# Performance work log

Hardware: AMD Instinct MI355X
Metric: run time of the kernel (lower is better)

## Reference

```python
"""One layer of a hybrid bidirectional encoder trunk with three parallel gated branches, applied to two request groups with the same parameter arrays.

Inputs:
  x_prompt   (BATCH, SEQ, D_MODEL)          mem_prompt (BATCH, N_MEM, D_MODEL)
  x_sample   (DEC_BATCH, DEC_SEQ, D_MODEL)  mem_sample (DEC_BATCH, N_MEM, D_MODEL)
  followed by the shared weights.
Outputs: (y_prompt (BATCH, SEQ, D_MODEL), y_sample (DEC_BATCH, DEC_SEQ, D_MODEL))

Layer: h = RMSNorm_pre(x); a single combined input projection of h gives every branch its input and its SiLU gate,
plus per-branch merge-gate logits. Branches: (A) multi-scale centred pooling mixer, (B) GQA self-attention with
per-head q/k RMSNorm and 2-D axial rotary positions, (C) 4-head cross-attention into memory tokens.
Each branch output * silu(gate) -> its own projection to D_MODEL; merged by per-channel sigmoid gates; one output
projection; RMSNorm_post; residual add.
"""
import jax, jax.numpy as jnp
from jax import lax
import numpy as np

D_MODEL = 1024
BATCH = 2
SEQ = 8192
DEPTH = 1
DEC_BATCH = 16
DEC_SEQ = 4096

GRID_W = 64
N_MEM = 256
EPS = 1e-6
POOL_GROUPS = 4
POOL_GROUP_DIM = D_MODEL // 8
POOL_WIDTH = POOL_GROUPS * POOL_GROUP_DIM
POOL_WINDOWS = (2, 4, 8, 16)
N_HEADS = 8
N_KV_HEADS = 2
HEAD_DIM = 64
ATTN_WIDTH = N_HEADS * HEAD_DIM
KV_WIDTH = N_KV_HEADS * HEAD_DIM
AXIS_DIM = HEAD_DIM // 2
ROPE_THETA = 10000.0
Q_BLOCK = 128
N_X_HEADS = 4
X_HEAD_DIM = D_MODEL // 8
X_WIDTH = N_X_HEADS * X_HEAD_DIM
N_BRANCH = 3
BRANCH_WIDTH = 512
IN_WIDTHS = (POOL_WIDTH, POOL_WIDTH, ATTN_WIDTH, KV_WIDTH, KV_WIDTH, ATTN_WIDTH, X_WIDTH, X_WIDTH, N_BRANCH * D_MODEL)
IN_DIM = 2 * POOL_WIDTH + 2 * ATTN_WIDTH + 2 * KV_WIDTH + 2 * X_WIDTH + N_BRANCH * D_MODEL


def rms_norm(x, g):
    xf = x.astype(jnp.float32)
    y = xf * lax.rsqrt(jnp.mean(xf * xf, axis=-1, keepdims=True) + EPS)
    return (y * g.astype(jnp.float32)).astype(x.dtype)


def axial_rope_tables(L):
    rows = L // GRID_W
    row = jnp.repeat(jnp.arange(rows, dtype=jnp.float32), GRID_W)
    col = jnp.tile(jnp.arange(GRID_W, dtype=jnp.float32), rows)
    inv = ROPE_THETA ** (-jnp.arange(0, AXIS_DIM, 2, dtype=jnp.float32) / AXIS_DIM)
    ang = jnp.concatenate([row[:, None] * inv, col[:, None] * inv], axis=-1)
    return jnp.cos(ang), jnp.sin(ang)


def apply_rope(x, cos, sin):
    B, L, H, D = x.shape
    xf = x.astype(jnp.float32).reshape(B, L, H, D // 2, 2)
    x0, x1 = xf[..., 0], xf[..., 1]
    c = cos[None, :, None, :]
    s = sin[None, :, None, :]
    out = jnp.stack([x0 * c - x1 * s, x0 * s + x1 * c], axis=-1)
    return out.reshape(B, L, H, D).astype(x.dtype)


def multiscale_pool(u, w_pool, pool_scale):
    B, L, _ = u.shape
    uf = u.astype(jnp.float32).reshape(B, L, POOL_GROUPS, POOL_GROUP_DIM)
    cs = jnp.concatenate([jnp.zeros((B, 1, POOL_GROUPS, POOL_GROUP_DIM), jnp.float32),
                          jnp.cumsum(uf, axis=1)], axis=1)
    t = jnp.arange(L, dtype=jnp.int32)
    pooled = []
    for g, w in enumerate(POOL_WINDOWS):
        lo = jnp.clip(t - w // 2, 0, L)
        hi = jnp.clip(t + (w - 1 - w // 2) + 1, 0, L)
        csg = cs[:, :, g]
        ssum = jnp.take(csg, hi, axis=1) - jnp.take(csg, lo, axis=1)
        cnt = (hi - lo).astype(jnp.float32)
        pooled.append(ssum / cnt[None, :, None])
    pooled = jnp.stack(pooled, axis=2)
    mixed = (pooled - uf).astype(u.dtype)
    out = jnp.einsum('blgc,gcd->blgd', mixed, w_pool).reshape(B, L, POOL_WIDTH)
    return out * pool_scale


def self_attention(q, k, v):
    B, L = q.shape[:2]
    G = N_HEADS // N_KV_HEADS
    nb = L // Q_BLOCK
    qb = q.reshape(B, nb, Q_BLOCK, N_KV_HEADS, G, HEAD_DIM).transpose(1, 0, 2, 3, 4, 5)
    scale = HEAD_DIM ** -0.5

    def one_block(qblk):
        s = jnp.einsum('bqkgd,bskd->bkgqs', qblk, k).astype(jnp.float32) * scale
        p = jax.nn.softmax(s, axis=-1).astype(v.dtype)
        return jnp.einsum('bkgqs,bskd->bqkgd', p, v)

    o = lax.map(one_block, qb)
    return o.transpose(1, 0, 2, 3, 4, 5).reshape(B, L, ATTN_WIDTH)


def cross_attention(xq, mem_n, w_mem_kv):
    B, L, _ = xq.shape
    M = mem_n.shape[1]
    kv = mem_n @ w_mem_kv
    mk = kv[..., :X_WIDTH].reshape(B, M, N_X_HEADS, X_HEAD_DIM)
    mv = kv[..., X_WIDTH:].reshape(B, M, N_X_HEADS, X_HEAD_DIM)
    q = xq.reshape(B, L, N_X_HEADS, X_HEAD_DIM)
    s = jnp.einsum('blhd,bmhd->bhlm', q, mk).astype(jnp.float32) * (X_HEAD_DIM ** -0.5)
    p = jax.nn.softmax(s, axis=-1).astype(mv.dtype)
    return jnp.einsum('bhlm,bmhd->blhd', p, mv).reshape(B, L, X_WIDTH)


def encoder_layer(x, mem, ln_pre, ln_post, ln_mem, w_in, b_merge, q_norm, k_norm,
                  w_pool, pool_scale, w_mem_kv, w_branch, w_out):
    B, L, _ = x.shape
    h = rms_norm(x, ln_pre)
    z = h @ w_in
    split_at = np.cumsum(IN_WIDTHS)[:-1].tolist()
    (pool_in, pool_gate, q, k, v, attn_gate, xq, x_gate, merge_logits) = jnp.split(z, split_at, axis=-1)

    pool_out = multiscale_pool(pool_in, w_pool, pool_scale)

    cos, sin = axial_rope_tables(L)
    q = apply_rope(rms_norm(q.reshape(B, L, N_HEADS, HEAD_DIM), q_norm), cos, sin)
    k = apply_rope(rms_norm(k.reshape(B, L, N_KV_HEADS, HEAD_DIM), k_norm), cos, sin)
    attn_out = self_attention(q, k, v.reshape(B, L, N_KV_HEADS, HEAD_DIM))

    cross_out = cross_attention(xq, rms_norm(mem, ln_mem), w_mem_kv)

    branches = (pool_out * jax.nn.silu(pool_gate),
                attn_out * jax.nn.silu(attn_gate),
                cross_out * jax.nn.silu(x_gate))
    gates = jax.nn.sigmoid(merge_logits.reshape(B, L, N_BRANCH, D_MODEL) + b_merge)
    merged = jnp.zeros_like(x)
    for n in range(N_BRANCH):
        merged = merged + gates[:, :, n] * (branches[n] @ w_branch[n])

    y = rms_norm(merged @ w_out, ln_post)
    return x + y


def setup_inputs(seed: int = 0) -> dict:
    key = jax.random.key(seed)
    ks = jax.random.split(key, 20)
    f32 = jnp.float32
    nrm = lambda k, shape, s: (jax.random.normal(k, shape, f32) * s).astype(f32)
    return {
        "x_prompt": nrm(ks[0], (BATCH, SEQ, D_MODEL), 1.0),
        "x_sample": nrm(ks[1], (DEC_BATCH, DEC_SEQ, D_MODEL), 1.0),
        "mem_prompt": nrm(ks[2], (BATCH, N_MEM, D_MODEL), 1.0),
        "mem_sample": nrm(ks[3], (DEC_BATCH, N_MEM, D_MODEL), 1.0),
        "ln_pre": 1.0 + nrm(ks[4], (D_MODEL,), 0.02),
        "ln_post": 1.0 + nrm(ks[5], (D_MODEL,), 0.02),
        "ln_mem": 1.0 + nrm(ks[6], (D_MODEL,), 0.02),
        "w_in": nrm(ks[7], (D_MODEL, IN_DIM), D_MODEL ** -0.5),
        "b_merge": nrm(ks[8], (N_BRANCH, D_MODEL), 0.01),
        "q_norm": 1.0 + nrm(ks[9], (HEAD_DIM,), 0.02),
        "k_norm": 1.0 + nrm(ks[10], (HEAD_DIM,), 0.02),
        "w_pool": nrm(ks[11], (POOL_GROUPS, POOL_GROUP_DIM, POOL_GROUP_DIM), POOL_GROUP_DIM ** -0.5),
        "pool_scale": 1.0 + nrm(ks[12], (POOL_WIDTH,), 0.1),
        "w_mem_kv": nrm(ks[13], (D_MODEL, 2 * X_WIDTH), D_MODEL ** -0.5),
        "w_branch": nrm(ks[14], (N_BRANCH, BRANCH_WIDTH, D_MODEL), BRANCH_WIDTH ** -0.5),
        "w_out": nrm(ks[15], (D_MODEL, D_MODEL), D_MODEL ** -0.5),
    }


def reference(x_prompt, x_sample, mem_prompt, mem_sample, ln_pre, ln_post, ln_mem, w_in, b_merge,
              q_norm, k_norm, w_pool, pool_scale, w_mem_kv, w_branch, w_out):
    y_prompt = x_prompt
    y_sample = x_sample
    for _ in range(DEPTH):
        y_prompt = encoder_layer(y_prompt, mem_prompt, ln_pre, ln_post, ln_mem, w_in, b_merge, q_norm, k_norm,
                                 w_pool, pool_scale, w_mem_kv, w_branch, w_out)
        y_sample = encoder_layer(y_sample, mem_sample, ln_pre, ln_post, ln_mem, w_in, b_merge, q_norm, k_norm,
                                 w_pool, pool_scale, w_mem_kv, w_branch, w_out)
    return (y_prompt, y_sample)
```

## Files before the change

### kernel.hip

```cpp
#include <hip/hip_runtime.h>
#include <hip/hip_cooperative_groups.h>
#include <cstdio>
#include <cstdint>
#include <cmath>
#include <hip/hip_bf16.h>
namespace cg = cooperative_groups;
#ifndef DUP_MASK
#define DUP_MASK 0
#endif

#define LAS __attribute__((address_space(3)))
typedef unsigned short bf16_t;
typedef short bf16x8 __attribute__((ext_vector_type(8)));
typedef short s16x4 __attribute__((ext_vector_type(4)));
typedef float f32x4 __attribute__((ext_vector_type(4)));
typedef float f32x16 __attribute__((ext_vector_type(16)));
typedef unsigned u32x4 __attribute__((ext_vector_type(4)));
typedef unsigned u32x2 __attribute__((ext_vector_type(2)));
typedef float f32x2_t __attribute__((ext_vector_type(2)));
typedef __bf16 bf16x2_t __attribute__((ext_vector_type(2)));

constexpr int DM = 1024;
constexpr int T_P = 2 * 8192, T_S = 16 * 4096, T = T_P + T_S;
constexpr int L_P = 8192, L_S = 4096;
// ... 385 lines not shown
  #undef DMA_V
  #undef CMASK
  #undef START
  #undef RESC
  #undef ROT
}
constexpr int ATTN_LDS_BYTES=LDS_BYTES;
#undef SBAR
#undef WAIT_BAR
}

__device__ __forceinline__ unsigned xb_ld(unsigned* p)              { return __hip_atomic_load(p, __ATOMIC_RELAXED, __HIP_MEMORY_SCOPE_AGENT); }
__device__ __forceinline__ unsigned xb_add(unsigned* p, unsigned v) { return __hip_atomic_fetch_add(p, v, __ATOMIC_RELAXED, __HIP_MEMORY_SCOPE_AGENT); }
#define XB_TMO      128
#define XB_XCNT(j)  (256  + 64 * (j))
#define XB_XSUB(j)  (1280 + 64 * (j))
#define XB_XGEN(j)  (2304 + 64 * (j))
#define XB_TOP      3328
#define XB_TOPGEN   3392
#define XCD_BAR_WORDS 3456
#define XB_SPIN_CAP (1u << 18)

__device__ __forceinline__ unsigned xb_xcc_id() { return (unsigned)__builtin_amdgcn_s_getreg((3 << 11) | 20) & 0xFu; }
#define XB_SPIN(cond, bar) do { unsigned _sp = 0; while (cond) { __builtin_amdgcn_s_sleep(1); \
    if ((++_sp & 255u) == 0u) { if (xb_ld(&(bar)[XB_TMO])) break; if (_sp > XB_SPIN_CAP) { atomicAdd(&(bar)[XB_TMO], 1u); break; } } } } while (0)

struct XcdBarrier {
    unsigned* bar; unsigned x;
    volatile LAS unsigned* st;
};

__device__ __forceinline__ XcdBarrier xcd_barrier_post(unsigned* bar, volatile LAS unsigned* st) {
    XcdBarrier b; b.bar = bar; b.x = xb_xcc_id(); b.st = st;
    if (threadIdx.x == 0) (void)xb_add(&bar[XB_XCNT(b.x)], 1u);
    return b;
}
__device__ __forceinline__ void xcd_barrier_complete(unsigned* bar, unsigned x, unsigned& nloc, unsigned& nx) {
    const unsigned G = gridDim.x * gridDim.y * gridDim.z;
    unsigned sum, cnt, mine, sp = 0u;
    for (;;) {
        sum = 0u; cnt = 0u; mine = 0u;
#pragma unroll
        for (unsigned j = 0; j < 16; ++j) { const unsigned c = xb_ld(&bar[XB_XCNT(j)]); sum += c; cnt += (c > 0u) ? 1u : 0u; mine = (j == x) ? c : mine; }
        if (sum == G) break;
        __builtin_amdgcn_s_sleep(1);
        if ((++sp & 255u) == 0u) { if (xb_ld(&bar[XB_TMO])) break; if (sp > XB_SPIN_CAP) { atomicAdd(&bar[XB_TMO], 1u); break; } }
    }
    nloc = mine > 0u ? mine : 1u; nx = cnt > 0u ? cnt : 1u;
}

__device__ __forceinline__ void xcd_barrier(const XcdBarrier& b) {
    asm volatile("s_waitcnt vmcnt(0)" ::: "memory");
    __syncthreads();
    if (threadIdx.x == 0) {
        unsigned* bar = b.bar;
        __builtin_amdgcn_s_waitcnt(0);
        unsigned nloc = b.st[0], nx = b.st[1];
        if (nloc == 0u) { xcd_barrier_complete(bar, b.x, nloc, nx); b.st[0] = nloc; b.st[1] = nx; }
        const unsigned old = xb_add(&bar[XB_XSUB(b.x)], 1u);
        const unsigned gen = old / nloc;
        if (old + 1u == (gen + 1u) * nloc) {
            __builtin_amdgcn_fence(__ATOMIC_RELEASE, "agent");
            asm volatile("s_waitcnt vmcnt(0)" ::: "memory");
            const unsigned og = xb_add(&bar[XB_TOP], 1u);
            const unsigned tg = og / nx;
            if (og + 1u == (tg + 1u) * nx) xb_add(&bar[XB_TOPGEN], 1u);
            else XB_SPIN(xb_ld(&bar[XB_TOPGEN]) == tg, bar);
            __builtin_amdgcn_fence(__ATOMIC_ACQUIRE, "agent");
            xb_add(&bar[XB_XGEN(b.x)], 1u);
            asm volatile("s_waitcnt vmcnt(0)" ::: "memory");
        } else {
            XB_SPIN(xb_ld(&bar[XB_XGEN(b.x)]) == gen, bar);
            __builtin_amdgcn_fence(__ATOMIC_ACQUIRE, "agent");
            asm volatile("s_waitcnt vmcnt(0)" ::: "memory");
        }
    }
    __syncthreads();
}

using pg8::Unit;
typedef f32x4 AccT[2][2][4][2];

struct EpiStore {
    const float* pscale;
    __device__ __forceinline__ void operator()(const AccT& acc, const Unit& u, int wr, int wc, int fr, int fq) const {
        asm volatile("" : "+v"(fr), "+v"(fq));
        bf16_t* base = (bf16_t*)u.O; const int ldc = u.ldc, kind = u.kind; const float sc = u.sc;
#pragma unroll
        for (int ai = 0; ai < 2; ++ai)
#pragma unroll
            for (int m = 0; m < 4; ++m) {
                bf16_t* rowp = base + (size_t)(ai * 128 + wr * 64 + m * 16 + fr) * ldc + wc * 32 + 8 * fq;
#pragma unroll
                for (int bj = 0; bj < 2; ++bj) {
                    f32x4 v0 = acc[ai][bj][m][0], v1 = acc[ai][bj][m][1];
                    if (kind == 1) {
#pragma unroll
                        for (int e = 0; e < 4; ++e) { v0[e] = siluf_(v0[e]); v1[e] = siluf_(v1[e]); }
                    } else if (kind == 2) { v0 = v0 * sc; v1 = v1 * sc; }
                    u32x4 w; w.x = pk2(v0[0], v0[1]); w.y = pk2(v0[2], v0[3]); w.z = pk2(v1[0], v1[1]); w.w = pk2(v1[2], v1[3]);
                    *(u32x4*)(rowp + bj * 128) = w;
                }
            }
    }
};
struct EpiGate {
    const float* bmerge; char* scr;
    __device__ __forceinline__ void operator()(const AccT& acc, const Unit& u, int wr, int wc, int fr, int fq) const {
        asm volatile("" : "+v"(fr), "+v"(fq));
        int tid = threadIdx.x; const int n = u.aux; asm volatile("" : "+v"(tid));
        u32x4* gst = (u32x4*)scr;
        if (u.kind == 0) {
            const float* bp = bmerge + n * 1024 + u.c0 + wc * 32 + 8 * fq;
            f32x4 bb[2][2];
#pragma unroll
            for (int bj = 0; bj < 2; ++bj) { bb[bj][0] = *(const f32x4*)(bp + bj * 128); bb[bj][1] = *(const f32x4*)(bp + bj * 128 + 4); }
#pragma unroll
            for (int bj = 0; bj < 2; ++bj) {
#pragma unroll
                for (int ai = 0; ai < 2; ++ai)
#pragma unroll
                    for (int m = 0; m < 4; ++m) {
                        const f32x4 v0 = (acc[ai][bj][m][0] + bb[bj][0]) * (-LOG2E), v1 = (acc[ai][bj][m][1] + bb[bj][1]) * (-LOG2E);
                        u32x4 w; w.x = pk2(__builtin_amdgcn_exp2f(v0[0]), __builtin_amdgcn_exp2f(v0[1])); w.y = pk2(__builtin_amdgcn_exp2f(v0[2]), __builtin_amdgcn_exp2f(v0[3]));
                        w.z = pk2(__builtin_amdgcn_exp2f(v1[0]), __builtin_amdgcn_exp2f(v1[1])); w.w = pk2(__builtin_amdgcn_exp2f(v1[2]), __builtin_amdgcn_exp2f(v1[3]));
                        gst[((ai * 2 + bj) * 4 + m) * 512 + tid] = w;
                    }
                asm volatile("" ::: "memory");
            }
        } else {
            bf16_t* base = (bf16_t*)u.O;
            u32x4* mst = (u32x4*)(scr + 131072);
#pragma unroll
            for (int ai = 0; ai < 2; ++ai) {
                u32x4 g[8], pm[8];
#pragma unroll
                for (int e = 0; e < 8; ++e) { const int si = (ai * 2 + (e & 1)) * 4 + (e >> 1); g[e] = gst[si * 512 + tid]; if (n > 0) pm[e] = mst[si * 512 + tid]; }
#pragma unroll
                for (int e = 0; e < 8; ++e) {
                    const int bj = e & 1, m = e >> 1, si = (ai * 2 + bj) * 4 + m;
                    f32x4 v0 = acc[ai][bj][m][0], v1 = acc[ai][bj][m][1];
#define GSIG(x_) fast_rcp(1.0f + (x_))
                    v0[0] *= GSIG(bflo(g[e].x)); v0[1] *= GSIG(bfhi(g[e].x)); v0[2] *= GSIG(bflo(g[e].y)); v0[3] *= GSIG(bfhi(g[e].y));
                    v1[0] *= GSIG(bflo(g[e].z)); v1[1] *= GSIG(bfhi(g[e].z)); v1[2] *= GSIG(bflo(g[e].w)); v1[3] *= GSIG(bfhi(g[e].w));
#undef GSIG
                    if (n > 0) { v0[0] += bflo(pm[e].x); v0[1] += bfhi(pm[e].x); v0[2] += bflo(pm[e].y); v0[3] += bfhi(pm[e].y);
                                 v1[0] += bflo(pm[e].z); v1[1] += bfhi(pm[e].z); v1[2] += bflo(pm[e].w); v1[3] += bfhi(pm[e].w); }
                    u32x4 w; w.x = pk2(v0[0], v0[1]); w.y = pk2(v0[2], v0[3]); w.z = pk2(v1[0], v1[1]); w.w = pk2(v1[2], v1[3]);
                    if (n < 2) mst[si * 512 + tid] = w;
                    else *(u32x4*)(base + (size_t)(ai * 128 + wr * 64 + m * 16 + fr) * 1024 + wc * 32 + 8 * fq + bj * 128) = w;
                }
                asm volatile("" ::: "memory");
            }
        }
    }
};
struct EpiOut {
    float* ss; unsigned* cnt; const float* xp; const float* xs; const float* gpost; float* out;
    __device__ __forceinline__ void operator()(const AccT& acc, const Unit& u, int wr, int wc, int fr, int fq) const {
        asm volatile("" : "+v"(fr), "+v"(fq));
        const int pm = u.r0 >> 8;
        const float* xb = (u.r0 < T_P) ? xp + (size_t)u.r0 * DM : xs + (size_t)(u.r0 - T_P) * DM;
        float* ob = out + (size_t)u.r0 * DM;
        const int colb = u.c0 + wc * 32 + 8 * fq;
        f32x4 gg[2][2], xv[4][2][2];
#pragma unroll
        for (int bj = 0; bj < 2; ++bj) { gg[bj][0] = *(const f32x4*)(gpost + colb + bj * 128); gg[bj][1] = *(const f32x4*)(gpost + colb + bj * 128 + 4); }
#pragma unroll
        for (int m = 0; m < 4; ++m) { const int row = wr * 64 + m * 16 + fr;
#pragma unroll
            for (int bj = 0; bj < 2; ++bj) { const size_t off = (size_t)row * DM + colb + bj * 128; xv[m][bj][0] = *(const f32x4*)(xb + off); xv[m][bj][1] = *(const f32x4*)(xb + off + 4); } }
#pragma unroll
        for (int ai = 0; ai < 2; ++ai)
#pragma unroll
            for (int m = 0; m < 4; ++m) {
                float s = 0.f;
#pragma unroll
                for (int bj = 0; bj < 2; ++bj) {
                    const f32x4 v0 = acc[ai][bj][m][0], v1 = acc[ai][bj][m][1];
                    s += (v0[0] * v0[0] + v0[1] * v0[1]) + (v0[2] * v0[2] + v0[3] * v0[3]) + (v1[0] * v1[0] + v1[1] * v1[1]) + (v1[2] * v1[2] + v1[3] * v1[3]);
                }
                s += __shfl_xor(s, 16); s += __shfl_xor(s, 32);
                if (fq == 0) __hip_atomic_fetch_add(ss + u.r0 + ai * 128 + wr * 64 + m * 16 + fr, s, __ATOMIC_RELAXED, __HIP_MEMORY_SCOPE_AGENT);
            }
        asm volatile("s_waitcnt vmcnt(0)" ::: "memory");
        __builtin_amdgcn_s_barrier();
        if (threadIdx.x == 0) __hip_atomic_fetch_add(cnt + pm, 1u, __ATOMIC_RELAXED, __HIP_MEMORY_SCOPE_AGENT);
        { unsigned sp = 0;
          while ((unsigned)__builtin_amdgcn_readfirstlane(__hip_atomic_load(cnt + pm, __ATOMIC_RELAXED, __HIP_MEMORY_SCOPE_AGENT)) < 4u && sp < (1u << 22)) { __builtin_amdgcn_s_sleep(2); ++sp; } }
        asm volatile("" ::: "memory");
        float sv[2][4];
#pragma unroll
        for (int ai = 0; ai < 2; ++ai)
#pragma unroll
            for (int m = 0; m < 4; ++m) sv[ai][m] = __hip_atomic_load(ss + u.r0 + ai * 128 + wr * 64 + m * 16 + fr, __ATOMIC_RELAXED, __HIP_MEMORY_SCOPE_AGENT);
#pragma unroll
        for (int ai = 0; ai < 2; ++ai) {
            if (ai == 1) {
#pragma unroll
                for (int m = 0; m < 4; ++m) { const int row = 128 + wr * 64 + m * 16 + fr;
#pragma unroll
                    for (int bj = 0; bj < 2; ++bj) { const size_t off = (size_t)row * DM + colb + bj * 128; xv[m][bj][0] = *(const f32x4*)(xb + off); xv[m][bj][1] = *(const f32x4*)(xb + off + 4); } }
            }
#pragma unroll
            for (int m = 0; m < 4; ++m) { const int row = ai * 128 + wr * 64 + m * 16 + fr;
                const float rinv = 1.0f / sqrtf(sv[ai][m] * (1.f / 1024.f) + EPS);
#pragma unroll
                for (int bj = 0; bj < 2; ++bj) { const size_t off = (size_t)row * DM + colb + bj * 128;
                    *(f32x4*)(ob + off) = xv[m][bj][0] + acc[ai][bj][m][0] * rinv * gg[bj][0];
                    *(f32x4*)(ob + off + 4) = xv[m][bj][1] + acc[ai][bj][m][1] * rinv * gg[bj][1]; } }
            asm volatile("" ::: "memory");
        }
    }
};

struct Ptrs {
    unsigned char* ws;
    __device__ __forceinline__ char* at(size_t off) const { return (char*)ws + off; }
};
struct SchedP1 {
    Ptrs P; int G, c;
    __device__ __forceinline__ bool next(int i, Unit& u) const {
        const int L = i * G + c; constexpr int N1 = 320 * 13, N2 = 18 * 4;
        if (L >= N1 + N2) return false;
        u.nt = 16; u.aux = 0; u.sc = 1.f;
        if (L < N1) {
            int pm, pn; pg8::tile_order(L, 320, 13, pm, pn);
            u.A = P.at(WS_XN) + (size_t)pm * 256 * 2048; u.B = P.at(WS_WIN) + (size_t)pn * 256 * 2048; u.r0 = pm * 256;
            size_t dst; int col, ldc = 1024, kind = 0;
            if (pn < 2) { dst = WS_ZA; col = pn * 256; }
            else if (pn < 4) { dst = WS_ZA; col = 512 + (pn - 2) * 256; kind = 1; }
            else if (pn < 6) { dst = WS_ZB; col = (pn - 4) * 256; }
            else if (pn == 6) { dst = WS_ZD; col = 0; ldc = 256; }
            else if (pn < 9) { dst = WS_ZB; col = 512 + (pn - 7) * 256; kind = 1; }
            else if (pn < 11) { dst = WS_ZC; col = (pn - 9) * 256; kind = 2; u.sc = C2_CROSS; }
            else { dst = WS_ZC; col = 512 + (pn - 11) * 256; kind = 1; }
            u.kind = kind; u.ldc = ldc; u.c0 = col; u.O = P.at(dst) + ((size_t)pm * 256 * ldc + col) * 2;
        } else {
            const int l = L - N1, pm = l >> 2, pn = l & 3;
            u.A = P.at(WS_MEMN) + (size_t)pm * 256 * 2048; u.B = P.at(WS_WMKV) + (size_t)pn * 256 * 2048; u.r0 = pm * 256; u.c0 = pn * 256;
            u.kind = 0; u.ldc = 1024; u.O = P.at(WS_MKV) + ((size_t)pm * 256 * 1024 + pn * 256) * 2;
        }
        return true;
    }
};
struct SchedMerge {
    Ptrs P; int G, c;
    __device__ __forceinline__ bool next(int i, Unit& u) const {
        const int ti = i / 6, sub = i - ti * 6; const int L = ti * G + c; if (L >= 1280) return false;
        int pm, pn; pg8::tile_order(L, 320, 4, pm, pn);
        const int n = sub >> 1; u.aux = n; u.r0 = pm * 256; u.c0 = pn * 256; u.ldc = 1024; u.sc = 1.f;
        u.O = P.at(WS_ZA) + ((size_t)pm * 256 * 1024 + pn * 256) * 2;
        if ((sub & 1) == 0) { u.kind = 0; u.nt = 16; u.A = P.at(WS_XN) + (size_t)pm * 256 * 2048; u.B = P.at(WS_WIN) + (size_t)(ZW + n * 1024 + pn * 256) * 2048; }
        else { u.kind = 1; u.nt = 8;
            u.A = P.at(n == 0 ? WS_MIX : (n == 1 ? WS_ZB : WS_ZC)) + (size_t)pm * 256 * 2048;
            u.B = P.at(n < 2 ? WS_WB01 : WS_WB2P) + ((size_t)pn * 256 * 1024 + (n == 1 ? 512 : 0)) * 2; }
        return true;
    }
};
struct SchedOut {
    Ptrs P; int G, c;
    __device__ __forceinline__ bool next(int i, Unit& u) const {
        const int L = i * G + c; if (L >= 1280) return false;
        int pm, pn; pg8::tile_order(L, 320, 4, pm, pn);
        u.A = P.at(WS_ZA) + (size_t)pm * 256 * 2048; u.B = P.at(WS_WOUT) + (size_t)pn * 256 * 2048;
        u.nt = 16; u.kind = 0; u.r0 = pm * 256; u.c0 = pn * 256; u.aux = 0; u.ldc = 1024; u.sc = 1.f;
        u.O = P.at(WS_XN) + ((size_t)pm * 256 * 1024 + pn * 256) * 2;
        return true;
    }
};

__device__ __forceinline__ void cross_attn_phase(bf16_t* ZC, const bf16_t* MKV, LAS unsigned char* lds, int vcu, int G) {
    constexpr int D = 128, KPL = 136, VPL = 260;
    const int tid = threadIdx.x, lane = tid & 63, r32 = lane & 31, hi = lane >> 5; const int wid = __builtin_amdgcn_readfirstlane(tid >> 6);
    LAS bf16_t* Ks = (LAS bf16_t*)lds;
    LAS bf16_t* Vt = (LAS bf16_t*)(lds + 256 * KPL * 2);
    LAS float* wsf = (LAS float*)(lds + 256 * KPL * 2 + D * VPL * 2) + wid * 32;
    const int i_lo = (int)((long)vcu * 1280 / G), i_hi = (int)((long)(vcu + 1) * 1280 / G);
    int loaded = -1;
    for (int I = i_lo; I < i_hi; ++I) {
        int bh, qt, row0;
        if (I < 256) { bh = I >> 5; qt = I & 31; row0 = (bh >> 2) * L_P + qt * 256; }
        else { const int J = I - 256; bh = 8 + (J >> 4); qt = J & 15; row0 = T_P + ((bh >> 2) - 2) * L_S + qt * 256; }
        const int b = bh >> 2, h = bh & 3;
        if (bh != loaded) {
            __syncthreads();
            const bf16_t* Kg = MKV + (size_t)b * NMEM * 1024 + h * 128; const bf16_t* Vg = Kg + 512;
#pragma unroll
            for (int c = 0; c < 8; ++c) { const int idx = tid + c * 512, key = idx >> 4, ch = idx & 15;
                const u32x4 kv = *(const u32x4*)(Kg + (size_t)key * 1024 + ch * 8), vv = *(const u32x4*)(Vg + (size_t)key * 1024 + ch * 8);
                *(LAS u32x4*)(Ks + key * KPL + ch * 8) = kv;
                const unsigned w[4] = {vv.x, vv.y, vv.z, vv.w};
#pragma unroll
                for (int j = 0; j < 4; ++j) { Vt[(ch * 8 + 2 * j) * VPL + key] = (bf16_t)(w[j] & 0xffffu); Vt[(ch * 8 + 2 * j + 1) * VPL + key] = (bf16_t)(w[j] >> 16); } }
            __syncthreads();
            loaded = bh;
        }
        bf16_t* Q = ZC + (size_t)(row0 + wid * 32) * 1024 + h * 128;
        bf16x8 qf[D / 16];
#pragma unroll
        for (int d0 = 0; d0 < D / 16; ++d0) qf[d0] = *(const bf16x8*)(Q + (size_t)r32 * 1024 + d0 * 16 + hi * 8);
        f32x16 o[D / 32];
#pragma unroll
        for (int dt = 0; dt < D / 32; ++dt)
#pragma unroll
            for (int r = 0; r < 16; ++r) o[dt][r] = 0.f;
        float m_run = -1e30f, l_run = 0.f;
#pragma unroll 1
        for (int kt = 0; kt < 4; ++kt) {
            f32x16 s0, s1;
#pragma unroll
            for (int r = 0; r < 16; ++r) { s0[r] = 0.f; s1[r] = 0.f; }
#pragma unroll
            for (int d0 = 0; d0 < D / 16; ++d0) {
                const bf16x8 a0 = *(const LAS bf16x8*)(Ks + (kt * 64 + r32) * KPL + d0 * 16 + hi * 8);
                const bf16x8 a1 = *(const LAS bf16x8*)(Ks + (kt * 64 + 32 + r32) * KPL + d0 * 16 + hi * 8);
// ... 94 lines not shown
        w.x = pk2(va[j].x * ia * gg.x, va[j].y * ia * gg.y); w.y = pk2(va[j].z * ia * gg.z, va[j].w * ia * gg.w); pa[64 * j] = w;
        w.x = pk2(vb[j].x * ib * gg.x, vb[j].y * ib * gg.y); w.y = pk2(vb[j].z * ib * gg.z, vb[j].w * ib * gg.w); pb[64 * j] = w; }
}

__device__ __forceinline__ void rms_row4_to_bf16(const float* x0, const float* x1, const float* x2, const float* x3, const float* g, bf16_t* o0, bf16_t* o1, bf16_t* o2, bf16_t* o3, int lane) {
    const f32x4* r[4] = {(const f32x4*)x0 + lane, (const f32x4*)x1 + lane, (const f32x4*)x2 + lane, (const f32x4*)x3 + lane}; const f32x4* gr = (const f32x4*)g + lane;
    u32x2* po[4] = {(u32x2*)o0 + lane, (u32x2*)o1 + lane, (u32x2*)o2 + lane, (u32x2*)o3 + lane};
    f32x4 v[4][4]; float sq[4] = {0.f, 0.f, 0.f, 0.f};
#pragma unroll
    for (int q = 0; q < 4; ++q)
#pragma unroll
        for (int j = 0; j < 4; ++j) v[q][j] = __builtin_nontemporal_load(r[q] + 64 * j);
#pragma unroll
    for (int q = 0; q < 4; ++q)
#pragma unroll
        for (int j = 0; j < 4; ++j) sq[q] += (v[q][j].x * v[q][j].x + v[q][j].y * v[q][j].y) + (v[q][j].z * v[q][j].z + v[q][j].w * v[q][j].w);
#pragma unroll
    for (int o = 1; o < 64; o <<= 1) { sq[0] += __shfl_xor(sq[0], o); sq[1] += __shfl_xor(sq[1], o); sq[2] += __shfl_xor(sq[2], o); sq[3] += __shfl_xor(sq[3], o); }
#pragma unroll
    for (int j = 0; j < 4; ++j) { const f32x4 gg = gr[64 * j];
#pragma unroll
        for (int q = 0; q < 4; ++q) { const float iv = 1.0f / sqrtf(sq[q] * (1.f / 1024.f) + EPS); u32x2 w;
            w.x = pk2(v[q][j].x * iv * gg.x, v[q][j].y * iv * gg.y); w.y = pk2(v[q][j].z * iv * gg.z, v[q][j].w * iv * gg.w); po[q][64 * j] = w; } }
}

struct Args { const float* in[16]; float* out; unsigned char* ws; };

__global__ void __launch_bounds__(512) fwd_megakernel(Args args) {
    extern __shared__ __attribute__((aligned(16))) unsigned char lds_raw[];
    LAS unsigned char* lds = (LAS unsigned char*)lds_raw;
    cg::grid_group grid = cg::this_grid();
    volatile LAS unsigned* xb_st = (volatile LAS unsigned*)(lds + LDS_BYTES - 16);
    if (threadIdx.x == 0) { xb_st[0] = 0u; xb_st[1] = 0u; }
    __syncthreads();
    const XcdBarrier xbar = xcd_barrier_post((unsigned*)(args.ws + WS_BAR), xb_st);
    const int tid = threadIdx.x, lane = tid & 63; const int wave = __builtin_amdgcn_readfirstlane(tid >> 6);
    const int G = gridDim.x, bx = blockIdx.x;
    const int vcu = (G % 8 == 0) ? (bx % 8) * (G / 8) + bx / 8 : bx;
    const int gw = vcu * NWAVES + wave, NGW = G * NWAVES;
    unsigned char* ws = args.ws; Ptrs P{ws};
    const float* x_prompt = args.in[0]; const float* x_sample = args.in[1]; const float* mem_prompt = args.in[2]; const float* mem_sample = args.in[3];
    const float* ln_pre = args.in[4]; const float* ln_post = args.in[5]; const float* ln_mem = args.in[6]; const float* w_in = args.in[7];
    const float* b_merge = args.in[8]; const float* q_norm = args.in[9]; const float* k_norm = args.in[10]; const float* w_pool = args.in[11];
    const float* pool_scale = args.in[12]; const float* w_mem_kv = args.in[13]; const float* w_branch = args.in[14]; const float* w_out = args.in[15];
    bf16_t* XN = (bf16_t*)(ws + WS_XN); bf16_t* ZA = (bf16_t*)(ws + WS_ZA); bf16_t* ZB = (bf16_t*)(ws + WS_ZB); bf16_t* ZC = (bf16_t*)(ws + WS_ZC);
    bf16_t* ZD = (bf16_t*)(ws + WS_ZD); bf16_t* MIX = (bf16_t*)(ws + WS_MIX); bf16_t* MEMN = (bf16_t*)(ws + WS_MEMN); bf16_t* MKV = (bf16_t*)(ws + WS_MKV);
    float* SS = (float*)(ws + WS_SS);

    {
        LAS float* scr = (LAS float*)(lds + wave * 16384);
        constexpr int I_IN = 16 * 184, I_SQ = 16 * 32, I_BR = 8 * 32;
        constexpr int NITEMS = I_IN + 2 * I_SQ + 3 * I_BR;
        for (int it = gw; it < NITEMS; it += NGW) {
            int r = it;
            if (r < I_IN) { transpose_item(w_in + 512, IN_DIM, 184, (bf16_t*)(ws + WS_WIN) + (size_t)512 * 1024, scr, r, lane); continue; } r -= I_IN;
            if (r < I_SQ) { transpose_item(w_mem_kv, 1024, 32, (bf16_t*)(ws + WS_WMKV), scr, r, lane); continue; } r -= I_SQ;
            if (r < I_SQ) { transpose_item(w_out, 1024, 32, (bf16_t*)(ws + WS_WOUT), scr, r, lane); continue; } r -= I_SQ;
            if (r < 3 * I_BR) { const int n = r / I_BR; r -= n * I_BR;
                transpose_item(w_branch + (size_t)n * 512 * 1024, 1024, 32, (bf16_t*)(ws + (n < 2 ? WS_WB01 : WS_WB2P)) + (n == 1 ? 512 : 0), scr, r, lane); continue; }
        }
        for (int it = NGW - 1 - gw; it < 128 * 4 * 2; it += NGW) {
            const int kb = it >> 3, g = (it >> 1) & 3, dh = it & 1, d = dh * 64 + lane;
            const float* wi = w_in + (size_t)(kb * 8) * IN_DIM + g * 128; const float* wp = w_pool + (size_t)g * 128 * 128 + d;
            float a8[8] = {0.f, 0.f, 0.f, 0.f, 0.f, 0.f, 0.f, 0.f};
#pragma unroll 4
            for (int c = 0; c < 128; ++c) { const float b = wp[(size_t)c * 128];
#pragma unroll
                for (int kk = 0; kk < 8; ++kk) a8[kk] += wi[(size_t)kk * IN_DIM + c] * b; }
            u32x4 o; o.x = pk2(a8[0], a8[1]); o.y = pk2(a8[2], a8[3]); o.z = pk2(a8[4], a8[5]); o.w = pk2(a8[6], a8[7]);
            *(u32x4*)((bf16_t*)(ws + WS_WIN) + (size_t)(g * 128 + d) * 1024 + kb * 8) = o;
        }
        for (int m = gw; m < T; m += 4 * NGW) {
            const float* xr[4]; int mr[4];
#pragma unroll
            for (int q = 0; q < 4; ++q) { const int mq = m + q * NGW; mr[q] = (mq < T) ? mq : m; xr[q] = (mr[q] < T_P) ? x_prompt + (size_t)mr[q] * DM : x_sample + (size_t)(mr[q] - T_P) * DM; }
            rms_row4_to_bf16(xr[0], xr[1], xr[2], xr[3], ln_pre, XN + (size_t)mr[0] * DM, XN + (size_t)mr[1] * DM, XN + (size_t)mr[2] * DM, XN + (size_t)mr[3] * DM, lane);
        }
        for (int m = gw; m < MEMROWS; m += NGW) { const float* xr = (m < 2 * NMEM) ? mem_prompt + (size_t)m * DM : mem_sample + (size_t)(m - 2 * NMEM) * DM; rms_row_to_bf16(xr, ln_mem, MEMN + (size_t)m * DM, lane); }
        for (int i = bx * 512 + tid; i < T; i += G * 512) SS[i] = 0.f;
        if (bx == 0 && tid < 320) ((unsigned*)(ws + WS_CNT))[tid] = 0u;
    }
    grid.sync();

    { SchedP1 S{P, G, bx}; EpiStore E{pool_scale}; pg8::gemm_phase(lds, S, E); }
#if DUP_MASK & 1
    __syncthreads();
    { SchedP1 S{P, G, bx}; EpiStore E{pool_scale}; pg8::gemm_phase(lds, S, E); }
#endif
    xcd_barrier(xbar);

    {
        for (int base = gw * 8; base < T * 2; base += NGW * 8 * 8) {
            u32x4 raw4[8];
#pragma unroll
            for (int uu = 0; uu < 8; ++uu) { const int it = base + uu * NGW * 8 + (lane >> 3);
                if (it < T * 2) { const int tok = it >> 1, hh = 8 + (it & 1), sub = lane & 7;
                    const bf16_t* ptr = (hh < 8) ? ZB + (size_t)tok * 1024 + hh * 64 + sub * 8 : ZD + (size_t)tok * 256 + (hh - 8) * 64 + sub * 8;
                    raw4[uu] = *(const u32x4*)ptr; } else raw4[uu] = (u32x4){0u, 0u, 0u, 0u}; }
#pragma unroll
            for (int uu = 0; uu < 8; ++uu) {
                const int it = base + uu * NGW * 8 + (lane >> 3);
                const bool ok = it < T * 2;
                const int tok = it >> 1, hh = 8 + (it & 1), sub = lane & 7;
                bf16_t* ptr = (hh < 8) ? ZB + (size_t)tok * 1024 + hh * 64 + sub * 8 : ZD + (size_t)tok * 256 + (hh - 8) * 64 + sub * 8;
                const u32x4 raw = raw4[uu];
                float v[8] = {bflo(raw.x), bfhi(raw.x), bflo(raw.y), bfhi(raw.y), bflo(raw.z), bfhi(raw.z), bflo(raw.w), bfhi(raw.w)};
                float ssq = 0.f;
#pragma unroll
                for (int j = 0; j < 8; ++j) ssq += v[j] * v[j];
                ssq += __shfl_xor(ssq, 1); ssq += __shfl_xor(ssq, 2); ssq += __shfl_xor(ssq, 4);
                const float rinv = 1.0f / sqrtf(ssq * (1.f / 64.f) + EPS);
                const float* gn = ((hh < 8) ? q_norm : k_norm) + sub * 8;
                const int tl = (tok < T_P) ? (tok & (L_P - 1)) : ((tok - T_P) & (L_S - 1));
                const float pos = (sub < 4) ? (float)(tl >> 6) : (float)(tl & 63);
                const float osc = (hh < 8) ? C2_SELF : 1.0f;
                float o[8];
#pragma unroll
                for (int jj = 0; jj < 4; ++jj) {
                    const int fi = (sub & 3) * 4 + jj;
                    const float inv = __builtin_amdgcn_exp2f(-(float)(2 * fi) * (13.287712379549449f / 32.0f));
                    const float rev = pos * inv * 0.15915494309189535f;
                    const float cs = __builtin_amdgcn_cosf(rev), sn = __builtin_amdgcn_sinf(rev);
                    const float y0 = v[2 * jj] * rinv * gn[2 * jj], y1 = v[2 * jj + 1] * rinv * gn[2 * jj + 1];
                    o[2 * jj] = (y0 * cs - y1 * sn) * osc; o[2 * jj + 1] = (y0 * sn + y1 * cs) * osc;
                }
                u32x4 w; w.x = pk2(o[0], o[1]); w.y = pk2(o[2], o[3]); w.z = pk2(o[4], o[5]); w.w = pk2(o[6], o[7]);
                if (ok) *(u32x4*)ptr = w;
            }
        }
        for (int it = gw; it < 4 * (T / 32); it += NGW) {
            const int g = (it + it / NGW) & 3, tok0 = ((it >> 2) * 4 + (lane >> 4)) * 8, col = g * 128 + (lane & 15) * 8;
            const int Lq = (tok0 < T_P) ? L_P : L_S; const int tl0 = (tok0 < T_P) ? (tok0 & (L_P - 1)) : ((tok0 - T_P) & (L_S - 1));
            const bf16_t* bp = ZA + (size_t)tok0 * 1024 + col;
            const f32x4 p0 = *(const f32x4*)(pool_scale + col), p1 = *(const f32x4*)(pool_scale + col + 4);
            u32x4 gt[4];
#pragma unroll
            for (int i = 0; i < 4; ++i) gt[i] = *(const u32x4*)(bp + (size_t)i * 1024 + 512);
#define UNP(V_, F_) { F_[0] = bflo((V_).x); F_[1] = bfhi((V_).x); F_[2] = bflo((V_).y); F_[3] = bfhi((V_).y); F_[4] = bflo((V_).z); F_[5] = bfhi((V_).z); F_[6] = bflo((V_).w); F_[7] = bfhi((V_).w); }
#define MK(j_) (((unsigned)(tl0 - W_ / 2 + (j_)) < (unsigned)Lq) ? 1.f : 0.f)
#define POOL_RUN(WW) { constexpr int W_ = WW; constexpr int NR = 8 + W_ - 1; u32x4 rw[NR]; \
                _Pragma("unroll") for (int j = 0; j < NR; ++j) { const bool ok = (unsigned)(tl0 - W_ / 2 + j) < (unsigned)Lq; rw[j] = *(const u32x4*)(bp + (ok ? (j - W_ / 2) : 0) * 1024); } \
                float sm[8] = {0.f, 0.f, 0.f, 0.f, 0.f, 0.f, 0.f, 0.f}; float cnt = 0.f; \
                _Pragma("unroll") for (int j = 0; j < W_; ++j) { float f[8]; UNP(rw[j], f); const float mk = MK(j); cnt += mk; _Pragma("unroll") for (int e = 0; e < 8; ++e) sm[e] += mk * f[e]; } \
                _Pragma("unroll") for (int i = 0; i < 8; ++i) { \
                    const float ic = 1.0f / cnt; float c[8], gg[8]; UNP(rw[i + W_ / 2], c); UNP(gt[i & 3], gg); \
                    if (i == 3) { _Pragma("unroll") for (int q = 0; q < 4; ++q) gt[q] = *(const u32x4*)(bp + (size_t)(4 + q) * 1024 + 512); } \
                    u32x4 wv; wv.x = pk2((sm[0] * ic - c[0]) * p0.x * gg[0], (sm[1] * ic - c[1]) * p0.y * gg[1]); \
                    wv.y = pk2((sm[2] * ic - c[2]) * p0.z * gg[2], (sm[3] * ic - c[3]) * p0.w * gg[3]); \
                    wv.z = pk2((sm[4] * ic - c[4]) * p1.x * gg[4], (sm[5] * ic - c[5]) * p1.y * gg[5]); \
                    wv.w = pk2((sm[6] * ic - c[6]) * p1.z * gg[6], (sm[7] * ic - c[7]) * p1.w * gg[7]); \
                    *(u32x4*)(MIX + (size_t)(tok0 + i) * 1024 + col) = wv; \
                    if (i < 7) { float fa[8], fs[8]; UNP(rw[i + W_], fa); UNP(rw[i], fs); const float ma = MK(i + W_), ms = MK(i); cnt += ma - ms; \
                        _Pragma("unroll") for (int e = 0; e < 8; ++e) sm[e] += ma * fa[e] - ms * fs[e]; } } }
            if (g == 0) POOL_RUN(2) else if (g == 1) POOL_RUN(4) else if (g == 2) POOL_RUN(8) else POOL_RUN(16)
#undef POOL_RUN
#undef MK
#undef UNP
        }
        cross_attn_phase(ZC, MKV, lds, vcu, G);
    }
    xcd_barrier(xbar);

    {
        for (int L = vcu; L < 2560; L += G) {
            int row0, Lq, kvh, hq, qb;
            if (L < 2048) { const int grp = L >> 6, ui = L & 63; const int seq = grp >> 1; kvh = grp & 1; hq = ui >> 4; qb = ui & 15; row0 = T_P + seq * L_S; Lq = L_S; }
            else { const int p = L - 2048, grp = p >> 7, ui = p & 127; const int seq = grp >> 1; kvh = grp & 1; hq = ui >> 5; qb = ui & 31; row0 = seq * L_P; Lq = L_P; }
            const int h = kvh * 4 + hq;
            bf16_t* Qp = ZB + (size_t)(row0 + qb * 256) * 1024 + h * 64;
            const bf16_t* Kp = ZD + (size_t)row0 * 256 + kvh * 64;
#if DUP_MASK & 2
            attn_body::attn_unit<8>((const attn_body::bf16*)Qp, (const attn_body::bf16*)Kp, (const attn_body::bf16*)(Kp + 128), Lq / 64, (const attn_body::bf16*)(Qp + 512), (attn_body::bf16*)(ws + WS_SCR + (size_t)bx * SCR_PER_BLOCK), (char*)lds_raw, q_norm, qb * 256);
#endif
            attn_body::attn_unit<8>((const attn_body::bf16*)Qp, (const attn_body::bf16*)Kp, (const attn_body::bf16*)(Kp + 128), Lq / 64, (const attn_body::bf16*)(Qp + 512), (attn_body::bf16*)Qp, (char*)lds_raw, q_norm, qb * 256);
        }
    }
    xcd_barrier(xbar);

    { SchedMerge S{P, G, bx}; EpiGate E{b_merge, (char*)ws + WS_SCR + (size_t)bx * SCR_PER_BLOCK}; pg8::gemm_phase(lds, S, E); }
#if DUP_MASK & 4
    __syncthreads();
    { SchedMerge S{P, G, bx}; EpiGate E{b_merge, (char*)ws + WS_SCR + (size_t)bx * SCR_PER_BLOCK}; pg8::gemm_phase(lds, S, E); }
#endif
    xcd_barrier(xbar);

    { SchedOut S{P, G, bx}; EpiOut E{SS, (unsigned*)(ws + WS_CNT), x_prompt, x_sample, ln_post, args.out}; pg8::gemm_phase(lds, S, E); }
}

extern "C" void kernel_launch(void* const* d_in, const int* in_sizes, int n_in, void* d_out, int out_size, void* d_ws, size_t ws_size, hipStream_t stream) {
    static int grid_blocks = 0;
    if (grid_blocks == 0) {
        if (n_in != 16 || out_size != T * DM || ws_size < WS_END) { fprintf(stderr, "kernel_launch: unexpected shapes (n_in %d out %d ws %zu need %zu)\n", n_in, out_size, ws_size, (size_t)WS_END); grid_blocks = -1; return; }
        int dev = 0, cus = 0, per_cu = 0;
        hipGetDevice(&dev);
        hipDeviceGetAttribute(&cus, hipDeviceAttributeMultiprocessorCount, dev);
        if (hipFuncSetAttribute((const void*)fwd_megakernel, hipFuncAttributeMaxDynamicSharedMemorySize, LDS_BYTES) != hipSuccess) { fprintf(stderr, "kernel_launch: hipFuncSetAttribute failed\n"); grid_blocks = -1; return; }
        if (hipOccupancyMaxActiveBlocksPerMultiprocessor(&per_cu, (const void*)fwd_megakernel, 512, LDS_BYTES) != hipSuccess || per_cu < 1) { fprintf(stderr, "kernel_launch: occupancy query failed (%d)\n", per_cu); (void)hipGetLastError(); per_cu = 1; }
        grid_blocks = cus * 1;
        if (grid_blocks > 256) grid_blocks = 256;
    }
    if (grid_blocks < 0) return;
    if (hipMemsetAsync((char*)d_ws + WS_BAR, 0, XCD_BAR_WORDS * 4, stream) != hipSuccess) { fprintf(stderr, "kernel_launch: hipMemsetAsync failed\n"); return; }
    Args a{};
    for (int i = 0; i < 16; ++i) a.in[i] = (const float*)d_in[i];
    a.out = (float*)d_out; a.ws = (unsigned char*)d_ws;
    void* kargs[] = {&a};
    hipError_t e = hipLaunchCooperativeKernel((const void*)fwd_megakernel, dim3(grid_blocks), dim3(512), kargs, LDS_BYTES, stream);
    if (e != hipSuccess) fprintf(stderr, "cooperative launch failed: %s (grid %d)\n", hipGetErrorString(e), grid_blocks);
}
```

Before: 2.706 ms.

## Fuse K RMSNorm and axial RoPE into input-projection GEMM epilogue

```diff
diff --git a/kernel.hip b/kernel.hip
--- a/kernel.hip
+++ b/kernel.hip
@@ -491,10 +491,51 @@
 typedef f32x4 AccT[2][2][4][2];
 
 struct EpiStore {
-    const float* pscale;
+    const float* pscale; const float* kn; LAS float* xl;
     __device__ __forceinline__ void operator()(const AccT& acc, const Unit& u, int wr, int wc, int fr, int fq) const {
         asm volatile("" : "+v"(fr), "+v"(fq));
         bf16_t* base = (bf16_t*)u.O; const int ldc = u.ldc, kind = u.kind; const float sc = u.sc;
+        if (kind == 5) {
+            const int wid = wr * 4 + wc;
+#pragma unroll
+            for (int ai = 0; ai < 2; ++ai)
+#pragma unroll
+                for (int m = 0; m < 4; ++m) {
+                    const f32x4 v0 = acc[ai][0][m][0], v1 = acc[ai][0][m][1];
+                    float sq = (v0[0] * v0[0] + v0[1] * v0[1]) + (v0[2] * v0[2] + v0[3] * v0[3]) + (v1[0] * v1[0] + v1[1] * v1[1]) + (v1[2] * v1[2] + v1[3] * v1[3]);
+                    sq += __shfl_xor(sq, 16); sq += __shfl_xor(sq, 32);
+                    if (fq == 0) xl[((wid * 2 + ai) * 4 + m) * 16 + fr] = sq;
+                }
+            asm volatile("s_waitcnt lgkmcnt(0)" ::: "memory"); __builtin_amdgcn_s_barrier(); asm volatile("" ::: "memory");
+            const float* gp = kn + 32 * (wc & 1) + 8 * fq;
+            const f32x4 g0 = *(const f32x4*)gp, g1 = *(const f32x4*)(gp + 4);
+            float inv[4];
+#pragma unroll
+            for (int jj = 0; jj < 4; ++jj) inv[jj] = __builtin_amdgcn_exp2f(-(float)(2 * (4 * fq + jj)) * (13.287712379549449f / 32.0f)) * 0.15915494309189535f;
+#pragma unroll
+            for (int ai = 0; ai < 2; ++ai)
+#pragma unroll
+                for (int m = 0; m < 4; ++m) {
+                    const int row = ai * 128 + wr * 64 + m * 16 + fr, tok = u.r0 + row;
+                    const int tl = (tok < T_P) ? (tok & (L_P - 1)) : ((tok - T_P) & (L_S - 1));
+                    const float pos = (wc & 1) ? (float)(tl & 63) : (float)(tl >> 6);
+                    const int xi = ((wid * 2 + ai) * 4 + m) * 16 + fr;
+                    const float rinv = 1.0f / sqrtf((xl[xi] + xl[xi ^ 128]) * (1.f / 64.f) + EPS);
+                    f32x4 v0 = acc[ai][0][m][0] * rinv * g0, v1 = acc[ai][0][m][1] * rinv * g1;
+                    float c4[4], s4[4];
+#pragma unroll
+                    for (int jj = 0; jj < 4; ++jj) { const float rev = pos * inv[jj]; c4[jj] = __builtin_amdgcn_cosf(rev); s4[jj] = __builtin_amdgcn_sinf(rev); }
+                    bf16_t* rowp = base + (size_t)row * 256 + wc * 32 + 8 * fq;
+                    u32x4 w;
+                    w.x = pk2(v0[0] * c4[0] - v0[1] * s4[0], v0[0] * s4[0] + v0[1] * c4[0]); w.y = pk2(v0[2] * c4[1] - v0[3] * s4[1], v0[2] * s4[1] + v0[3] * c4[1]);
+                    w.z = pk2(v1[0] * c4[2] - v1[1] * s4[2], v1[0] * s4[2] + v1[1] * c4[2]); w.w = pk2(v1[2] * c4[3] - v1[3] * s4[3], v1[2] * s4[3] + v1[3] * c4[3]);
+                    *(u32x4*)rowp = w;
+                    const f32x4 a0 = acc[ai][1][m][0], a1 = acc[ai][1][m][1];
+                    w.x = pk2(a0[0], a0[1]); w.y = pk2(a0[2], a0[3]); w.z = pk2(a1[0], a1[1]); w.w = pk2(a1[2], a1[3]);
+                    *(u32x4*)(rowp + 128) = w;
+                }
+            return;
+        }
 #pragma unroll
         for (int ai = 0; ai < 2; ++ai)
 #pragma unroll
@@ -640,7 +681,7 @@
             if (pn < 2) { dst = WS_ZA; col = pn * 256; }
             else if (pn < 4) { dst = WS_ZA; col = 512 + (pn - 2) * 256; kind = 1; }
             else if (pn < 6) { dst = WS_ZB; col = (pn - 4) * 256; }
-            else if (pn == 6) { dst = WS_ZD; col = 0; ldc = 256; }
+            else if (pn == 6) { dst = WS_ZD; col = 0; ldc = 256; kind = 5; }
             else if (pn < 9) { dst = WS_ZB; col = 512 + (pn - 7) * 256; kind = 1; }
             else if (pn < 11) { dst = WS_ZC; col = (pn - 9) * 256; kind = 2; u.sc = C2_CROSS; }
             else { dst = WS_ZC; col = 512 + (pn - 11) * 256; kind = 1; }
@@ -901,52 +942,14 @@
     }
     grid.sync();
 
-    { SchedP1 S{P, G, bx}; EpiStore E{pool_scale}; pg8::gemm_phase(lds, S, E); }
+    { SchedP1 S{P, G, bx}; EpiStore E{pool_scale, k_norm, (LAS float*)(lds + 131072)}; pg8::gemm_phase(lds, S, E); }
 #if DUP_MASK & 1
     __syncthreads();
-    { SchedP1 S{P, G, bx}; EpiStore E{pool_scale}; pg8::gemm_phase(lds, S, E); }
+    { SchedP1 S{P, G, bx}; EpiStore E{pool_scale, k_norm, (LAS float*)(lds + 131072)}; pg8::gemm_phase(lds, S, E); }
 #endif
     xcd_barrier(xbar);
 
     {
-        for (int base = gw * 8; base < T * 2; base += NGW * 8 * 8) {
-            u32x4 raw4[8];
-#pragma unroll
-            for (int uu = 0; uu < 8; ++uu) { const int it = base + uu * NGW * 8 + (lane >> 3);
-                if (it < T * 2) { const int tok = it >> 1, hh = 8 + (it & 1), sub = lane & 7;
-                    const bf16_t* ptr = (hh < 8) ? ZB + (size_t)tok * 1024 + hh * 64 + sub * 8 : ZD + (size_t)tok * 256 + (hh - 8) * 64 + sub * 8;
-                    raw4[uu] = *(const u32x4*)ptr; } else raw4[uu] = (u32x4){0u, 0u, 0u, 0u}; }
-#pragma unroll
-            for (int uu = 0; uu < 8; ++uu) {
-                const int it = base + uu * NGW * 8 + (lane >> 3);
-                const bool ok = it < T * 2;
-                const int tok = it >> 1, hh = 8 + (it & 1), sub = lane & 7;
-                bf16_t* ptr = (hh < 8) ? ZB + (size_t)tok * 1024 + hh * 64 + sub * 8 : ZD + (size_t)tok * 256 + (hh - 8) * 64 + sub * 8;
-                const u32x4 raw = raw4[uu];
-                float v[8] = {bflo(raw.x), bfhi(raw.x), bflo(raw.y), bfhi(raw.y), bflo(raw.z), bfhi(raw.z), bflo(raw.w), bfhi(raw.w)};
-                float ssq = 0.f;
-#pragma unroll
-                for (int j = 0; j < 8; ++j) ssq += v[j] * v[j];
-                ssq += __shfl_xor(ssq, 1); ssq += __shfl_xor(ssq, 2); ssq += __shfl_xor(ssq, 4);
-                const float rinv = 1.0f / sqrtf(ssq * (1.f / 64.f) + EPS);
-                const float* gn = ((hh < 8) ? q_norm : k_norm) + sub * 8;
-                const int tl = (tok < T_P) ? (tok & (L_P - 1)) : ((tok - T_P) & (L_S - 1));
-                const float pos = (sub < 4) ? (float)(tl >> 6) : (float)(tl & 63);
-                const float osc = (hh < 8) ? C2_SELF : 1.0f;
-                float o[8];
-#pragma unroll
-                for (int jj = 0; jj < 4; ++jj) {
-                    const int fi = (sub & 3) * 4 + jj;
-                    const float inv = __builtin_amdgcn_exp2f(-(float)(2 * fi) * (13.287712379549449f / 32.0f));
-                    const float rev = pos * inv * 0.15915494309189535f;
-                    const float cs = __builtin_amdgcn_cosf(rev), sn = __builtin_amdgcn_sinf(rev);
-                    const float y0 = v[2 * jj] * rinv * gn[2 * jj], y1 = v[2 * jj + 1] * rinv * gn[2 * jj + 1];
-                    o[2 * jj] = (y0 * cs - y1 * sn) * osc; o[2 * jj + 1] = (y0 * sn + y1 * cs) * osc;
-                }
-                u32x4 w; w.x = pk2(o[0], o[1]); w.y = pk2(o[2], o[3]); w.z = pk2(o[4], o[5]); w.w = pk2(o[6], o[7]);
-                if (ok) *(u32x4*)ptr = w;
-            }
-        }
         for (int it = gw; it < 4 * (T / 32); it += NGW) {
             const int g = (it + it / NGW) & 3, tok0 = ((it >> 2) * 4 + (lane >> 4)) * 8, col = g * 128 + (lane & 15) * 8;
             const int Lq = (tok0 < T_P) ? L_P : L_S; const int tl0 = (tok0 < T_P) ? (tok0 & (L_P - 1)) : ((tok0 - T_P) & (L_S - 1));
@@ -978,7 +981,6 @@
         }
         cross_attn_phase(ZC, MKV, lds, vcu, G);
     }
-    xcd_barrier(xbar);
 
     {
         for (int L = vcu; L < 2560; L += G) {
```

Result: no change. 2.693 ms, median of 2 (-0.5%).
